# Kernel optimization log

Hardware: AMD Instinct MI355X
Metric: run time of the kernel (lower is better)

Reference implementation:

```python
"""Hybrid bidirectional encoder trunk: 4 layers of a Hymba-style parallel-head-group block.

Per layer (pre-RMSNorm, plain residual adds):
  x = x + 1/2 * SwiGLU_1(RMSNorm(x))                      (macaron half-step FFN, before mixing)
  h = RMSNorm(x); [v_pool | q | k | v] = h @ W_in          (ONE combined input projection)
     head group A (256 ch, 4 channel groups): multi-scale centred mean pooling (2/4/8/16) minus token,
                                              per-group linear map, per-channel scale
     head group B (768 ch, 12 heads x 64): partial-rotary dilated sliding-window attention, every head runs
                                              the (128,1),(512,4),(2048,16) branches, merged by softmax denominators
  x = x + concat(A, B) @ W_out                             (ONE output projection)
  x = x + 1/2 * SwiGLU_2(RMSNorm(x))                      (macaron half-step FFN, after mixing)
Final RMSNorm.

Inputs : x (BATCH, SEQ, D_MODEL) float32, positions (BATCH, SEQ) int32, per-layer stacked weights.
Output : (BATCH, SEQ, D_MODEL).
"""
import jax, jax.numpy as jnp
from jax import lax
import numpy as np

D_MODEL = 1024
BATCH = 8
SEQ = 2048
DEPTH = 4

MIX_WIDTH = D_MODEL
POOL_WIDTH = MIX_WIDTH // 4
POOL_WINDOWS = (2, 4, 8, 16)
POOL_GROUPS = len(POOL_WINDOWS)
POOL_GROUP_DIM = POOL_WIDTH // POOL_GROUPS
HEAD_DIM = 64
ATTN_WIDTH = MIX_WIDTH - POOL_WIDTH
N_HEADS = ATTN_WIDTH // HEAD_DIM
DILATED_PATTERNS = ((128, 1), (512, 4), (2048, 16))
ROPE_THETA = 500000.0
ROPE_DIM = HEAD_DIM // 4
D_FF = 2816
IN_PROJ_WIDTH = POOL_WIDTH + 3 * ATTN_WIDTH
NORM_EPS = 1e-6
MASK_VALUE = -1e30


def rmsnorm(x, g):
    xf = x.astype(jnp.float32)
    y = xf * lax.rsqrt(jnp.mean(xf * xf, axis=-1, keepdims=True) + NORM_EPS)
    return (y * g.astype(jnp.float32)).astype(x.dtype)


def swiglu(h, w_gate, w_up, w_down):
    return (jax.nn.silu(h @ w_gate) * (h @ w_up)) @ w_down


def rope_tables(positions):
    inv_freq = ROPE_THETA ** (-jnp.arange(0, ROPE_DIM, 2, dtype=jnp.float32) / ROPE_DIM)
    ang = positions.astype(jnp.float32)[..., None] * inv_freq
    return jnp.cos(ang)[:, :, None, :], jnp.sin(ang)[:, :, None, :]


def apply_partial_rope(t, cos, sin):
    tf = t.astype(jnp.float32)
    half = ROPE_DIM // 2
    t1, t2, rest = tf[..., :half], tf[..., half:ROPE_DIM], tf[..., ROPE_DIM:]
    rot = jnp.concatenate([t1 * cos - t2 * sin, t2 * cos + t1 * sin, rest], axis=-1)
    return rot.astype(t.dtype)


def multiscale_pool(v, pool_w, pool_scale):
    """v (B, S, POOL_WIDTH). Channel group g: centred mean over POOL_WINDOWS[g] positions
    (offsets -w/2 .. w/2-1, clipped at the borders, averaged over valid positions) minus the token,
    then per-group linear map and per-channel scale."""
    B, S, _ = v.shape
    vf = v.astype(jnp.float32).reshape(B, S, POOL_GROUPS, POOL_GROUP_DIM)
    cs = jnp.pad(lax.cumsum(vf, axis=1), ((0, 0), (1, 0), (0, 0), (0, 0)))
    pos = jnp.arange(S)
    means = []
    for g, w in enumerate(POOL_WINDOWS):
        lo = jnp.maximum(pos - w // 2, 0)
        hi = jnp.minimum(pos + w - 1 - w // 2, S - 1)
        cnt = (hi - lo + 1).astype(jnp.float32)
        means.append((cs[:, hi + 1, g] - cs[:, lo, g]) / cnt[None, :, None])
    pooled = jnp.stack(means, axis=2)
    diff = (pooled - vf).astype(v.dtype)
    y = jnp.einsum('bsgc,gcd->bsgd', diff, pool_w).reshape(B, S, POOL_WIDTH)
    return y * pool_scale


def dilated_branch(q, k, v, window, dilation):
    """Bidirectional dilated sliding window: query i attends to i + dilation*m, |m| <= window/(2*dilation).
    Keys are gathered by stride via the residue-class reshape (i = t*dilation + r), then a banded
    block sweep on the compressed sequence. Returns unnormalised numerator (B,S,H,Dh), row max (B,S,H),
    softmax denominator (B,S,H), all float32."""
    B, S, H, Dh = q.shape
    half = window // (2 * dilation)
    blk = half
    L = S // dilation
    nb = -(-L // blk)
    Lp = nb * blk

    def to_compressed(t):
        t = t.astype(jnp.float32).reshape(B, L, dilation, H, Dh)
        return jnp.pad(t, ((0, 0), (0, Lp - L), (0, 0), (0, 0), (0, 0)))

    def band(t):
        tp = jnp.pad(t, ((0, 0), (blk, blk), (0, 0), (0, 0), (0, 0)))
        tp = tp.reshape(B, nb + 2, blk, dilation, H, Dh)
        return jnp.concatenate([tp[:, :-2], tp[:, 1:-1], tp[:, 2:]], axis=2)

    qb = to_compressed(q).reshape(B, nb, blk, dilation, H, Dh)
    kb = band(to_compressed(k))
    vb = band(to_compressed(v))

    t_idx = jnp.arange(nb)[:, None] * blk + jnp.arange(blk)[None, :]
    j_idx = jnp.arange(nb)[:, None] * blk - blk + jnp.arange(3 * blk)[None, :]
    jj = j_idx[:, None, :]
    valid = (jnp.abs(jj - t_idx[:, :, None]) <= half) & (jj >= 0) & (jj < L)

    scale = 1.0 / np.sqrt(Dh)
    s = jnp.einsum('bnqrhd,bnkrhd->bnrhqk', qb, kb) * scale
    s = jnp.where(valid[None, :, None, None], s, MASK_VALUE)
    m = jnp.max(s, axis=-1, keepdims=True)
    p = jnp.exp(s - m)
    denom = jnp.sum(p, axis=-1)
    num = jnp.einsum('bnrhqk,bnkrhd->bnqrhd', p, vb)

    num = num.reshape(B, Lp, dilation, H, Dh)[:, :L].reshape(B, S, H, Dh)

    def stat_back(t):
        t = jnp.transpose(t, (0, 1, 4, 2, 3)).reshape(B, Lp, dilation, H)
        return t[:, :L].reshape(B, S, H)

    return num, stat_back(m[..., 0]), stat_back(denom)


def dilated_mixture_attention(q, k, v):
    """LongNet mixture of dilations: each head runs every (window, dilation) branch; branch outputs are
    combined with weights proportional to their softmax denominators (stable form via common max)."""
    branches = [dilated_branch(q, k, v, w, d) for (w, d) in DILATED_PATTERNS]
    m_all = jnp.stack([b[1] for b in branches], axis=0)
    wts = jnp.exp(m_all - jnp.max(m_all, axis=0, keepdims=True))
    num = sum(wts[i][..., None] * branches[i][0] for i in range(len(branches)))
    den = sum(wts[i] * branches[i][2] for i in range(len(branches)))
    return (num / den[..., None]).astype(q.dtype)


def setup_inputs(seed: int = 0) -> dict:
    key = jax.random.key(seed)
    ks = jax.random.split(key, 20)
    f32 = jnp.float32

    def normal(k, shape, fan_in):
        return jax.random.normal(k, shape, f32) * (fan_in ** -0.5)

    def gain(k, shape):
        return jnp.ones(shape, f32) + 0.02 * jax.random.normal(k, shape, f32)

    x = jax.random.normal(ks[0], (BATCH, SEQ, D_MODEL), f32)
    start = jax.random.randint(ks[1], (BATCH, 1), 0, 4096, dtype=jnp.int32)
    positions = start + jnp.arange(SEQ, dtype=jnp.int32)[None, :]
    return {
        "x": x,
        "positions": positions,
        "ffn1_norm": gain(ks[2], (DEPTH, D_MODEL)),
        "ffn1_w_gate": normal(ks[3], (DEPTH, D_MODEL, D_FF), D_MODEL),
        "ffn1_w_up": normal(ks[4], (DEPTH, D_MODEL, D_FF), D_MODEL),
        "ffn1_w_down": normal(ks[5], (DEPTH, D_FF, D_MODEL), D_FF),
        "mix_norm": gain(ks[6], (DEPTH, D_MODEL)),
        "w_in": normal(ks[7], (DEPTH, D_MODEL, IN_PROJ_WIDTH), D_MODEL),
        "pool_w": normal(ks[8], (DEPTH, POOL_GROUPS, POOL_GROUP_DIM, POOL_GROUP_DIM), POOL_GROUP_DIM),
        "pool_scale": gain(ks[9], (DEPTH, POOL_WIDTH)),
        "w_out": normal(ks[10], (DEPTH, MIX_WIDTH, D_MODEL), MIX_WIDTH),
        "ffn2_norm": gain(ks[11], (DEPTH, D_MODEL)),
        "ffn2_w_gate": normal(ks[12], (DEPTH, D_MODEL, D_FF), D_MODEL),
        "ffn2_w_up": normal(ks[13], (DEPTH, D_MODEL, D_FF), D_MODEL),
        "ffn2_w_down": normal(ks[14], (DEPTH, D_FF, D_MODEL), D_FF),
        "final_norm": gain(ks[15], (D_MODEL,)),
    }


def reference(x, positions, ffn1_norm, ffn1_w_gate, ffn1_w_up, ffn1_w_down, mix_norm, w_in,
              pool_w, pool_scale, w_out, ffn2_norm, ffn2_w_gate, ffn2_w_up, ffn2_w_down, final_norm):
    B, S, _ = x.shape
    cos, sin = rope_tables(positions)
    for l in range(DEPTH):
        x = x + 0.5 * swiglu(rmsnorm(x, ffn1_norm[l]), ffn1_w_gate[l], ffn1_w_up[l], ffn1_w_down[l])

        h = rmsnorm(x, mix_norm[l])
        proj = h @ w_in[l]
        v_pool = proj[..., :POOL_WIDTH]
        q = proj[..., POOL_WIDTH:POOL_WIDTH + ATTN_WIDTH].reshape(B, S, N_HEADS, HEAD_DIM)
        k = proj[..., POOL_WIDTH + ATTN_WIDTH:POOL_WIDTH + 2 * ATTN_WIDTH].reshape(B, S, N_HEADS, HEAD_DIM)
        v = proj[..., POOL_WIDTH + 2 * ATTN_WIDTH:].reshape(B, S, N_HEADS, HEAD_DIM)

        y_pool = multiscale_pool(v_pool, pool_w[l], pool_scale[l])
        q = apply_partial_rope(q, cos, sin)
        k = apply_partial_rope(k, cos, sin)
        y_attn = dilated_mixture_attention(q, k, v).reshape(B, S, ATTN_WIDTH)

        mixed = jnp.concatenate([y_pool.astype(x.dtype), y_attn.astype(x.dtype)], axis=-1)
        x = x + mixed @ w_out[l]

        x = x + 0.5 * swiglu(rmsnorm(x, ffn2_norm[l]), ffn2_w_gate[l], ffn2_w_up[l], ffn2_w_down[l])
    return rmsnorm(x, final_norm)
```

## Files before the change

kernel.hip:

```cpp
#include <hip/hip_runtime.h>
#include <hip/hip_cooperative_groups.h>
#include <cstdio>
#include <cstdint>
#include <cmath>
namespace cg = cooperative_groups;
namespace pg8 {
#define PG8_LAS __attribute__((address_space(3)))
typedef unsigned short bf16_t;
typedef short bf16x8 __attribute__((ext_vector_type(8)));
typedef float f32x4 __attribute__((ext_vector_type(4)));
typedef unsigned u32x4 __attribute__((ext_vector_type(4)));
constexpr int BM = 256, BK = 64, HALF = 128, HTB = HALF * BK * 2  , STAGE_BYTES = 8 * HTB, NXCD = 8, WGM = 8;

__host__ __device__ __forceinline__ int lds_byte(int r, int c) { const int st = (r >> 4) * 2 + (c >> 5), rr = r & 15, cc = c & 31, ob = rr * 64 + cc * 2; return st * 1024 + (ob ^ (((ob >> 9) & 1) << 5)); }
__host__ __device__ __forceinline__ void stage_rc(int b, int& R, int& C) { const int st = b / 1024, sb = b % 1024, swz = sb ^ (((sb >> 9) & 1) << 5); R = (st >> 1) * 16 + swz / 64; C = (st & 1) * 32 + (swz % 64) / 2; }
__host__ __device__ __forceinline__ int perm32(int rho) { const int n = rho >> 4, i = rho & 15; return 8 * (i >> 2) + 4 * n + (i & 3); }

struct Unit { int pm, pn, par, roff; };
struct Gemm { const bf16_t* A; const bf16_t* Bt; int M, N, K, nkt; };

struct StaticOrder {
    int nM, nN, nwg, G, c, imax;
    __host__ __device__ void init(int M, int N, int G_, int c_) { nM = M / BM; nN = N / BM; nwg = nM * nN; G = G_; c = c_; imax = 1 << 30; }
    __host__ __device__ void decode(long L, Unit& u) const {
// ... 117 lines not shown
            for (int b = 0; b < 2; ++b)
#pragma unroll
                for (int m = 0; m < 4; ++m)
#pragma unroll
                    for (int n = 0; n < 2; ++n) acc[a][b][m][n] = (f32x4){0.f, 0.f, 0.f, 0.f};
        cur = nxt; cA = nA; cB = nB; ++ui;
        if constexpr (ALIGN_EPI) { if (wr == 1) PG8_BAR; }
    }
    PG8_WAIT_V(0);
    if constexpr (!ALIGN_EPI) { if (wr == 0) PG8_BAR; }
    PG8_BAR;
    if constexpr (Epi::AFTER_DRAIN) { E.fused(acc, cur, wr, wc, fr, fq, lds, wid, lane); S.done(cur); }
#undef PG8_SA
#undef PG8_SB
#undef PG8_STAGE
#undef PG8_LDA
#undef PG8_LDB
#undef PG8_MMA
#undef PG8_WAIT_V
#undef PG8_WAIT_L
#undef PG8_BAR
#undef PG8_SCHED
}
}

constexpr int DM = 1024, BATCH = 8, SEQ = 2048, DEPTH = 4, M = BATCH * SEQ;
constexpr int DFF = 2816, NGU = 2 * DFF, NIN = 2560, AW = 768, PWD = 256, NH = 12, HD = 64;
constexpr float NORM_EPS = 1e-6f;
constexpr float QSCALE = 0.125f * 1.4426950408889634f;

#define GAS __attribute__((address_space(1)))
#define LAS __attribute__((address_space(3)))
typedef unsigned short bf16_t;
typedef unsigned u32x4 __attribute__((ext_vector_type(4)));
typedef unsigned u32x2 __attribute__((ext_vector_type(2)));
typedef float f32x4 __attribute__((ext_vector_type(4)));
typedef float f32x16 __attribute__((ext_vector_type(16)));
typedef short bf16x8 __attribute__((ext_vector_type(8)));
typedef short s16x4 __attribute__((ext_vector_type(4)));

constexpr size_t MiB = 1u << 20;
constexpr size_t W_GU = (size_t)NGU * DM * 2, W_D = (size_t)DM * DFF * 2, W_IN = (size_t)NIN * DM * 2, W_OUT = (size_t)DM * DM * 2;
constexpr size_t LW_GU1 = 0, LW_D1 = LW_GU1 + W_GU, LW_IN = LW_D1 + W_D, LW_OUT = LW_IN + W_IN, LW_GU2 = LW_OUT + W_OUT, LW_D2 = LW_GU2 + W_GU, LW_SIZE = LW_D2 + W_D;
static_assert(LW_SIZE == 40 * MiB, "per-layer weight block");
constexpr size_t WS_W = 0;
constexpr size_t WS_XB = 160 * MiB;
constexpr size_t WS_A = 192 * MiB;
__host__ __device__ constexpr size_t off_q(int b) { return WS_A + (size_t)b * 8 * MiB; }
__host__ __device__ constexpr size_t off_vp(int b) { return WS_A + 4 * MiB + (size_t)b * 10 * MiB; }
__host__ __device__ constexpr size_t off_k(int b) { return WS_A + 5 * MiB + (size_t)b * 8 * MiB; }
__host__ __device__ constexpr size_t off_v(int b) { return WS_A + 8 * MiB + (size_t)b * 8 * MiB; }
__host__ __device__ constexpr size_t off_mix(int b) { return WS_A + (size_t)b * 7 * MiB; }
constexpr size_t WS_O = 280 * MiB;
constexpr size_t WS_STAT = 360 * MiB;
constexpr size_t WS_SSQ = 365 * MiB;
constexpr size_t WS_ROPE = 366 * MiB;
constexpr size_t WS_CTL = 367 * MiB, CTL_BYTES = 32768;
constexpr size_t WS_END = 368 * MiB;
__device__ __forceinline__ bf16_t* o_base(unsigned char* ws, unsigned char* dout, int br, int b) { return br < 2 ? (bf16_t*)(ws + WS_O) + (size_t)br * M * AW : (bf16_t*)(dout + (size_t)b * 5 * MiB); }
static_assert((size_t)M * DFF * 2 <= 88 * MiB && (size_t)3 * M * NH * 2 * 4 <= 5 * MiB, "ws map");

struct Args {
    const float* x; const int* pos;
    const float *n1, *g1, *u1, *d1, *nm, *win, *pw, *ps, *wout, *n2, *g2, *u2, *d2, *nf;
    float* out; unsigned char* ws;
    float inv_freq[8];
    int never, pad;
};

namespace epi {
using pg8::Unit; using pg8::BM; using pg8::HALF;
__device__ __forceinline__ float rinv_of(const float* P, int row) {
    const f32x4* p = (const f32x4*)(P + (size_t)row * 16);
    const f32x4 a = p[0], b = p[1], c = p[2], d = p[3];
    const float s = ((a[0] + a[1]) + (a[2] + a[3])) + ((b[0] + b[1]) + (b[2] + b[3])) + ((c[0] + c[1]) + (c[2] + c[3])) + ((d[0] + d[1]) + (d[2] + d[3]));
    return __builtin_amdgcn_rsqf(s * (1.0f / DM) + NORM_EPS);
}
template <class Base> struct RinvOrder : Base {
    const float* P; LAS float* tab;
    __device__ __forceinline__ void a_ready(const Unit& u) const { int t = threadIdx.x; asm volatile("" : "+v"(t)); if (t < 256 - u.roff) tab[u.par * 256 + t] = rinv_of(P, u.pm * BM + u.roff + t); }
};
__device__ __forceinline__ float silu_mul(float g, float u) {
    const float e = __builtin_amdgcn_exp2f(-1.4426950408889634f * g);
    return g * __builtin_amdgcn_rcpf(1.0f + e) * u;
}
template <int NAI> struct EpiSwiGLU {
    static constexpr bool PERM = true, AFTER_DRAIN = false;
    bf16_t* O; const LAS float* tab;
    __device__ __forceinline__ void operator()(const f32x4 (&acc)[2][2][4][2], const Unit& u, int wr, int wc, int fr, int fq) const {
        const int row0 = u.pm * BM + u.roff + wr * 64 + fr, col0 = u.pn * HALF + wc * 32 + 8 * fq;
#pragma unroll
        for (int ai = 0; ai < NAI; ++ai)
#pragma unroll
            for (int m = 0; m < 4; ++m) {
                const int row = row0 + ai * HALF + m * 16; const float ri = tab[u.par * 256 + ai * HALF + wr * 64 + m * 16 + fr];
                const f32x4 g0 = acc[ai][0][m][0] * ri, g1 = acc[ai][0][m][1] * ri, u0 = acc[ai][1][m][0] * ri, u1 = acc[ai][1][m][1] * ri;
                u32x4 w;
                w.x = pg8::cvt_pk_bf16(silu_mul(g0[0], u0[0]), silu_mul(g0[1], u0[1])); w.y = pg8::cvt_pk_bf16(silu_mul(g0[2], u0[2]), silu_mul(g0[3], u0[3]));
                w.z = pg8::cvt_pk_bf16(silu_mul(g1[0], u1[0]), silu_mul(g1[1], u1[1])); w.w = pg8::cvt_pk_bf16(silu_mul(g1[2], u1[2]), silu_mul(g1[3], u1[3]));
                *(u32x4*)(O + (size_t)row * DFF + col0) = w;
                if (m & 1) asm volatile("" ::: "memory");
            }
    }
};
struct EpiResid {
    static constexpr bool PERM = true, AFTER_DRAIN = false;
// ... 38 lines not shown
            u32x4 w; w.x = pg8::cvt_pk_bf16(a[0], a[1]); w.y = pg8::cvt_pk_bf16(a[2], a[3]); w.z = pg8::cvt_pk_bf16(b[0], b[1]); w.w = pg8::cvt_pk_bf16(b[2], b[3]);
            *(u32x4*)(XH + (size_t)row * DM + col0 + bj * HALF) = w;
            ss += (a[0] * a[0] + a[1] * a[1]) + (a[2] * a[2] + a[3] * a[3]) + (b[0] * b[0] + b[1] * b[1]) + (b[2] * b[2] + b[3] * b[3]);
        }
        ss += __shfl_xor(ss, 16); ss += __shfl_xor(ss, 32);
        if (fq == 0) P[(size_t)row * 16 + u.pn * 4 + wc] = ss;
    }
};
template <int NAI> struct EpiProj {
    static constexpr bool PERM = true, AFTER_DRAIN = false;
    bf16_t *VP, *Q, *K, *V; const LAS float* tab; const float* CS;
    __device__ __forceinline__ void operator()(const f32x4 (&acc)[2][2][4][2], const Unit& u, int wr, int wc, int fr, int fq) const {
        const int pn = u.pn;
        bf16_t* dst; int ld, cb;
        if (pn == 0) { dst = VP; ld = PWD; cb = 0; } else if (pn < 4) { dst = Q; ld = AW; cb = (pn - 1) * 256; } else if (pn < 7) { dst = K; ld = AW; cb = (pn - 4) * 256; } else { dst = V; ld = AW; cb = (pn - 7) * 256; }
        const bool ropetile = (pn >= 1 && pn <= 6);
        const bool ropelane = ropetile && !(wc & 1) && (fq < 2);
        const float sgn = (fq == 0) ? -1.f : 1.f;
        const float qs = (pn >= 1 && pn < 4) ? QSCALE : 1.f;
        const int row0 = u.pm * BM + u.roff + wr * 64 + fr, col0 = cb + wc * 32 + 8 * fq;
#pragma unroll
        for (int ai = 0; ai < NAI; ++ai)
#pragma unroll
            for (int m = 0; m < 4; ++m) {
                const int row = row0 + ai * HALF + m * 16; const float ri = tab[u.par * 256 + ai * HALF + wr * 64 + m * 16 + fr];
                f32x4 c0 = {1.f, 1.f, 1.f, 1.f}, c1 = c0, s0 = {0.f, 0.f, 0.f, 0.f}, s1 = s0;
                if (ropelane) { const f32x4* cs = (const f32x4*)(CS + (size_t)row * 16); c0 = cs[0]; c1 = cs[1]; s0 = cs[2]; s1 = cs[3]; }
#pragma unroll
                for (int bj = 0; bj < 2; ++bj) {
                    f32x4 v0 = acc[ai][bj][m][0] * ri, v1 = acc[ai][bj][m][1] * ri;
                    if (ropetile) {
                        f32x4 p0, p1;
#pragma unroll
                        for (int j = 0; j < 4; ++j) { p0[j] = __shfl_xor(v0[j], 16); p1[j] = __shfl_xor(v1[j], 16); }
                        if (ropelane) { v0 = v0 * c0 + p0 * s0 * sgn; v1 = v1 * c1 + p1 * s1 * sgn; }
                    }
                    v0 = v0 * qs; v1 = v1 * qs;
                    u32x4 w; w.x = pg8::cvt_pk_bf16(v0[0], v0[1]); w.y = pg8::cvt_pk_bf16(v0[2], v0[3]); w.z = pg8::cvt_pk_bf16(v1[0], v1[1]); w.w = pg8::cvt_pk_bf16(v1[2], v1[3]);
                    *(u32x4*)(dst + (size_t)row * ld + col0 + bj * HALF) = w;
                }
                if (m & 1) asm volatile("" ::: "memory");
            }
    }
};
}

namespace att {
constexpr int NSLOT = 448, KCS = NSLOT * 16 + 16, VDS = NSLOT * 64 + 64;
constexpr int L_K = 0, L_V = 8 * KCS, L_WS = L_V + 2 * VDS, L_OST = L_WS + 8 * 256, L_END = L_OST + 8 * 4096;
static_assert(L_END <= 149760, "attention LDS");
__device__ __forceinline__ int crow(int r, int hi) { return (r & 3) + 8 * (r >> 2) + 4 * hi; }
__device__ __forceinline__ s16x4 vtr(const LAS unsigned char* p) { return __builtin_bit_cast(s16x4, __builtin_amdgcn_ds_read_tr16_b64_v4i16((LAS s16x4*)p)); }
struct UD { int b, h, br, u; };
__device__ __forceinline__ UD decode(int uidg) { UD x; x.u = uidg & 7; x.br = (uidg >> 3) % 3; const int bh = uidg / 24; x.b = bh / NH; x.h = bh % NH; return x; }

__device__ __forceinline__ void load_kv(u32x4 (&val)[14], const UD& x, const unsigned char* ws, int tid) {
    const int br = x.br, u = x.u, sub = tid & 15, s0 = tid >> 4;
    const bf16_t* base = (const bf16_t*)(ws + ((sub < 8) ? off_k(x.b) : off_v(x.b))) + (size_t)x.b * SEQ * AW + x.h * HD + (sub & 7) * 8;
    if (br < 2) {
        const int d = (br == 0) ? 1 : 4, L = SEQ / d, T0 = (br == 0) ? 256 * u : 256 * (u & 1), cls = (br == 0) ? 0 : (u >> 1);
        const int k0 = T0 - 64 + s0;
        const bf16_t* p0 = base + ((long)k0 * d + cls) * AW; const long stride = (long)32 * d * AW;
#pragma unroll
        for (int i = 0; i < 14; ++i) { const int key = k0 + 32 * i; val[i] = (u32x4){0u, 0u, 0u, 0u};
            if ((i < 12) && (key >= 0) && (key < L)) val[i] = *(const u32x4*)(p0 + i * stride); }
    } else {
        const bf16_t* pa = base + ((long)(s0 - 64) * 16 + 2 * u) * AW; const bf16_t* pb = base + ((long)s0 * 16 + 2 * u + 1) * AW; const long stride = (long)32 * 16 * AW;
#pragma unroll
        for (int i = 0; i < 14; ++i) { val[i] = (u32x4){0u, 0u, 0u, 0u};
            if (i < 8) { const int key = s0 + 32 * i - 64; if ((key >= 0) && (key < 128)) val[i] = *(const u32x4*)(pa + i * stride); }
            else if (i < 12) val[i] = *(const u32x4*)(pb + (i - 8) * stride); }
    }
}
__device__ __forceinline__ void store_kv(LAS unsigned char* lds, const u32x4 (&val)[14], int tid) {
#pragma unroll
    for (int i = 0; i < 14; ++i) {
        const int piece = tid + 512 * i, slot = piece >> 4, sub = piece & 15;
        const int off = (sub < 8) ? (L_K + sub * KCS + slot * 16) : (L_V + ((sub - 8) >> 2) * VDS + slot * 64 + ((sub - 8) & 3) * 16);
        *(LAS u32x4*)(lds + off) = val[i];
    }
}
__device__ __forceinline__ void wave_geo(const UD& x, int wid, int& d, int& L, int& cls, int& t0, int& sbase) {
    const int br = x.br, u = x.u; d = (br == 0) ? 1 : (br == 1) ? 4 : 16; L = SEQ / d;
    if (br < 2) { const int T0 = (br == 0) ? 256 * u : 256 * (u & 1); cls = (br == 0) ? 0 : (u >> 1); t0 = T0 + 32 * wid; sbase = 32 * wid; }
    else { const int hw = wid >> 2; cls = 2 * u + hw; t0 = 32 * (wid & 3); sbase = 192 * hw + 32 * (wid & 3); }
}
__device__ __forceinline__ void load_q(bf16x8 (&qr)[4], const UD& x, const unsigned char* ws, int wid, int r32, int hi) {
    int d, L, cls, t0, sbase; wave_geo(x, wid, d, L, cls, t0, sbase);
    const bf16_t* Qb = (const bf16_t*)(ws + off_q(x.b));
    const size_t qtok = (size_t)x.b * SEQ + (size_t)(t0 + r32) * d + cls;
#pragma unroll
    for (int d0 = 0; d0 < 4; ++d0) qr[d0] = *(const bf16x8*)(Qb + qtok * AW + x.h * HD + d0 * 16 + hi * 8);
}
__device__ __forceinline__ void compute_a(LAS unsigned char* lds, const UD& x, const bf16x8 (&qr)[4], int wid, int lane, u32x4 (&pw)[10], float& mx_o, float& l_o) {
    const int r32 = lane & 31, hi = lane >> 5;
    int d, L, cls, t0, sbase; wave_geo(x, wid, d, L, cls, t0, sbase);
    f32x16 s[5];
#pragma unroll
    for (int ht = 0; ht < 5; ++ht) {
        const LAS unsigned char* kb = lds + L_K + hi * KCS + (sbase + 32 * ht + r32) * 16;
        f32x16 a = {};
#pragma unroll
        for (int d0 = 0; d0 < 4; ++d0) { const bf16x8 kf = *(const LAS bf16x8*)(kb + d0 * 2 * KCS); a = __builtin_amdgcn_mfma_f32_32x32x16_bf16(kf, qr[d0], a, 0, 0, 0); }
        s[ht] = a;
    }
    {
        const int dq = r32 - 4 * hi;
#pragma unroll
        for (int r = 0; r < 16; ++r) { const int cr = (r & 3) + 8 * (r >> 2); s[0][r] = (cr >= dq) ? s[0][r] : -INFINITY; s[4][r] = (cr <= dq) ? s[4][r] : -INFINITY; }
        if (t0 < 64) {
#pragma unroll
            for (int r = 0; r < 16; ++r) s[0][r] = -INFINITY;
            if (t0 < 32) {
#pragma unroll
                for (int r = 0; r < 16; ++r) s[1][r] = -INFINITY;
            }
        }
        if (t0 + 96 > L) {
#pragma unroll
            for (int r = 0; r < 16; ++r) s[4][r] = -INFINITY;
            if (t0 + 64 > L) {
#pragma unroll
                for (int r = 0; r < 16; ++r) s[3][r] = -INFINITY;
            }
        }
    }
    float mx = s[2][0];
#pragma unroll
    for (int ht = 0; ht < 5; ++ht)
#pragma unroll
        for (int r = 0; r < 16; ++r) mx = fmaxf(mx, s[ht][r]);
    mx = fmaxf(mx, __shfl_xor(mx, 32));
    float lsum = 0.f;
#pragma unroll
    for (int ht = 0; ht < 5; ++ht)
#pragma unroll
        for (int r = 0; r < 16; ++r) { const float p = __builtin_amdgcn_exp2f(s[ht][r] - mx); s[ht][r] = p; lsum += p; }
    lsum += __shfl_xor(lsum, 32);
#pragma unroll
    for (int g = 0; g < 10; ++g) {
        const int ht = g >> 1, rb = (g & 1) * 8;
        pw[g].x = pg8::cvt_pk_bf16(s[ht][rb + 0], s[ht][rb + 1]); pw[g].y = pg8::cvt_pk_bf16(s[ht][rb + 2], s[ht][rb + 3]); pw[g].z = pg8::cvt_pk_bf16(s[ht][rb + 4], s[ht][rb + 5]); pw[g].w = pg8::cvt_pk_bf16(s[ht][rb + 6], s[ht][rb + 7]);
    }
    mx_o = mx; l_o = lsum;
}
__device__ __forceinline__ void compute_b(LAS unsigned char* lds, const UD& x, unsigned char* ws, unsigned char* dout, int wid, int lane, const u32x4 (&pw)[10], float mx, float lsum) {
    const int r32 = lane & 31, hi = lane >> 5;
    int d, L, cls, t0, sbase; wave_geo(x, wid, d, L, cls, t0, sbase);
    const size_t tokb = (size_t)x.b * SEQ;
    const size_t qtok = tokb + (size_t)(t0 + r32) * d + cls;
    f32x16 o[2]; o[0] = f32x16{}; o[1] = f32x16{};
    const int vlane = ((lane >> 4) & 1) * 32 + (lane & 3) * 8 + (4 * hi + ((lane & 15) >> 2)) * 64;
#pragma unroll
    for (int g = 0; g < 10; ++g) {
        const bf16x8 pa = __builtin_bit_cast(bf16x8, pw[g]);
#pragma unroll
        for (int d0 = 0; d0 < 2; ++d0) {
            const LAS unsigned char* vp = lds + L_V + d0 * VDS + (sbase + 16 * g) * 64 + vlane;
            const s16x4 lo = vtr(vp), hh = vtr(vp + 512);
            const bf16x8 vf = (bf16x8){lo[0], lo[1], lo[2], lo[3], hh[0], hh[1], hh[2], hh[3]};
            o[d0] = __builtin_amdgcn_mfma_f32_32x32x16_bf16(pa, vf, o[d0], 0, 0, 0);
        }
    }
    LAS float* wsf = (LAS float*)(lds + L_WS + wid * 256);
    LAS bf16_t* stg = (LAS bf16_t*)(lds + L_OST + wid * 4096);
    if (hi == 0) {
        wsf[r32] = lsum;
        float* st = (float*)(ws + WS_STAT) + (((size_t)x.br * M + qtok) * NH + x.h) * 2; st[0] = mx; st[1] = lsum;
    }
    asm volatile("s_waitcnt lgkmcnt(0)" ::: "memory");
#pragma unroll
    for (int r = 0; r < 16; ++r) {
        const int qrow = crow(r, hi); const float rl = __builtin_amdgcn_rcpf(wsf[qrow]);
        const unsigned a = pg8::cvt_pk_bf16(o[0][r] * rl, o[1][r] * rl);
        stg[qrow * 64 + r32] = (bf16_t)(a & 0xffffu); stg[qrow * 64 + 32 + r32] = (bf16_t)(a >> 16);
    }
    asm volatile("s_waitcnt lgkmcnt(0)" ::: "memory");
    bf16_t* Ob = o_base(ws, dout, x.br, x.b);
#pragma unroll
    for (int i = 0; i < 4; ++i) {
        const int row = i * 8 + (lane >> 3), ch = lane & 7;
        const u32x4 v = *(const LAS u32x4*)(stg + row * 64 + ch * 8);
        *(u32x4*)(Ob + (tokb + (size_t)(t0 + row) * d + cls) * AW + x.h * HD + ch * 8) = v;
    }
}
__device__ __forceinline__ void phase(LAS unsigned char* lds, unsigned char* ws, unsigned char* dout, int first, int step, int limit) {
    int tid_ = threadIdx.x; asm volatile("" : "+v"(tid_));
    const int tid = tid_, lane = tid & 63; const int wid = __builtin_amdgcn_readfirstlane(tid >> 6);
    if (first >= limit) return;
    u32x4 val[14];
    load_kv(val, decode(first), ws, tid);
    for (int uid = first; uid < limit; uid += step) {
        const UD x = decode(uid);
        bf16x8 qr[4]; load_q(qr, x, ws, wid, lane & 31, lane >> 5);
        store_kv(lds, val, tid);
        __syncthreads();
        u32x4 pw[10]; float mx, lsum;
        compute_a(lds, x, qr, wid, lane, pw, mx, lsum);
        if (uid + step < limit) load_kv(val, decode(uid + step), ws, tid);
        compute_b(lds, x, ws, dout, wid, lane, pw, mx, lsum);
        __syncthreads();
    }
}
}

__device__ __forceinline__ float bf2f(unsigned short h) { return __uint_as_float((unsigned)h << 16); }
__device__ __forceinline__ float wave_sum(float v) {
#pragma unroll
    for (int o = 1; o < 64; o <<= 1) v += __shfl_xor(v, o);
    return v;
}
__device__ __forceinline__ unsigned f2bf(float f) { unsigned u = __float_as_uint(f); return (u + 0x7fffu + ((u >> 16) & 1u)) >> 16; }
__device__ __forceinline__ unsigned pk2(float lo, float hi) { return f2bf(lo) | (f2bf(hi) << 16); }

struct TrItem { const float* W; const float* gain; bf16_t* WT; int N, k0, n0, ldw, drow0; };
__device__ __forceinline__ void tr_load(f32x4 (&v)[16], const TrItem& t, int lane) {
    const int kr = lane >> 4, nc = 4 * (lane & 15);
#pragma unroll
    for (int i = 0; i < 16; ++i) v[i] = *(const f32x4*)(t.W + (size_t)(t.k0 + 4 * i + kr) * t.N + t.n0 + nc);
}
__device__ __forceinline__ void tr_finish(const f32x4 (&v)[16], const TrItem& t, LAS float* scr, int lane) {
    const int kr = lane >> 4, nc = 4 * (lane & 15);
#pragma unroll
    for (int i = 0; i < 16; ++i) { const int kk = 4 * i + kr; const float gg = t.gain ? t.gain[t.k0 + kk] : 1.f; LAS float* s = scr + kk * 65 + nc;
        s[0] = v[i][0] * gg; s[1] = v[i][1] * gg; s[2] = v[i][2] * gg; s[3] = v[i][3] * gg; }
    asm volatile("s_waitcnt lgkmcnt(0)" ::: "memory");
    const int c = lane & 7;
#pragma unroll
    for (int j = 0; j < 8; ++j) { const int n = (lane >> 3) + 8 * j; const LAS float* s = scr + (8 * c) * 65 + n;
        u32x4 o; o.x = pk2(s[0 * 65], s[1 * 65]); o.y = pk2(s[2 * 65], s[3 * 65]); o.z = pk2(s[4 * 65], s[5 * 65]); o.w = pk2(s[6 * 65], s[7 * 65]);
        *(u32x4*)(t.WT + (size_t)(t.drow0 + n) * t.ldw + t.k0 + 8 * c) = o; }
    asm volatile("s_waitcnt lgkmcnt(0)" ::: "memory");
}
constexpr int I_G = 16 * 44, I_D = 44 * 16, I_IN = 16 * 40, I_O = 12 * 16, I_LAYER = 6 * I_G + I_IN + I_O;
static_assert(I_G == I_D, "item counts");
__device__ __forceinline__ TrItem tr_decode(const Args& a, int it) {
    TrItem t; const int l = it / I_LAYER; int r = it % I_LAYER;
    unsigned char* wl = a.ws + WS_W + (size_t)l * LW_SIZE;
    if (r < 6 * I_G) {
        const int seg = r / I_G; r = r % I_G;
        const int ffn = seg / 3, kind = seg % 3;
        if (kind < 2) {
            t.W = (kind == 0 ? (ffn ? a.g2 : a.g1) : (ffn ? a.u2 : a.u1)) + (size_t)l * DM * DFF; t.gain = (ffn ? a.n2 : a.n1) + (size_t)l * DM;
            t.WT = (bf16_t*)(wl + (ffn ? LW_GU2 : LW_GU1)); t.N = DFF; t.ldw = DM;
            const int kb = r / 44, nb = r % 44; t.k0 = 64 * kb; t.n0 = 64 * nb; t.drow0 = 256 * (t.n0 / 128) + 128 * kind + (t.n0 % 128);
        } else {
            t.W = (ffn ? a.d2 : a.d1) + (size_t)l * DFF * DM; t.gain = nullptr; t.WT = (bf16_t*)(wl + (ffn ? LW_D2 : LW_D1)); t.N = DM; t.ldw = DFF;
            const int kb = r / 16, nb = r % 16; t.k0 = 64 * kb; t.n0 = 64 * nb; t.drow0 = 64 * nb;
        }
    } else if (r < 6 * I_G + I_IN) {
        r -= 6 * I_G; const int kb = r / 40, nb = r % 40;
        t.W = a.win + (size_t)l * DM * NIN; t.gain = a.nm + (size_t)l * DM; t.WT = (bf16_t*)(wl + LW_IN); t.N = NIN; t.ldw = DM; t.k0 = 64 * kb; t.n0 = 64 * nb; t.drow0 = 64 * nb;
    } else {
// ... 68 lines not shown
    unsigned char* ws = a.ws;
    const float* __restrict__ ST = (const float*)(ws + WS_STAT);
    const int g = lane >> 4, hw = 1 << g;
    for (int tokp = tok0 + gw; tokp < tok0 + ntok; tokp += 2 * NGW) {
        u32x2 vv[2][16], me[2]; int cnt[2]; float mm[2][2][3], ll[2][2][3]; u32x4 ov[2][2][3];
#pragma unroll
        for (int q = 0; q < 2; ++q) {
            const int tok = (tokp + q * NGW < tok0 + ntok) ? tokp + q * NGW : tokp;
            const int bb = tok >> 11, s = tok & (SEQ - 1);
            const bf16_t* base = (const bf16_t*)(ws + off_vp(bb)) + (size_t)(tok - s) * PWD + 4 * lane;
            cnt[q] = 0;
#pragma unroll
            for (int jj = 0; jj < 16; ++jj) { const int j = s - hw + jj; const bool ok = (jj < 2 * hw) && (j >= 0) && (j < SEQ);
                vv[q][jj] = (u32x2){0u, 0u}; if (ok) vv[q][jj] = *(const u32x2*)(base + (size_t)j * PWD); cnt[q] += ok ? 1 : 0; }
            me[q] = *(const u32x2*)(base + (size_t)s * PWD);
#pragma unroll
            for (int it = 0; it < 2; ++it) {
                const int chunk = (it * 64 + lane < 96) ? it * 64 + lane : 95, h = chunk >> 3;
#pragma unroll
                for (int i = 0; i < 3; ++i) { const float* st = ST + (((size_t)i * M + tok) * NH + h) * 2; mm[q][it][i] = st[0]; ll[q][it][i] = st[1]; ov[q][it][i] = *(const u32x4*)(o_base(ws, (unsigned char*)a.out, i, bb) + (size_t)tok * AW + chunk * 8); }
            }
        }
#pragma unroll
        for (int q = 0; q < 2; ++q) {
            const int tok = (tokp + q * NGW < tok0 + ntok) ? tokp + q * NGW : tokp;
            bf16_t* MIX = (bf16_t*)(ws + off_mix(tok >> 11));
            float s0 = 0.f, s1 = 0.f, s2 = 0.f, s3 = 0.f;
#pragma unroll
            for (int jj = 0; jj < 16; ++jj) { s0 += __uint_as_float(vv[q][jj].x << 16); s1 += __uint_as_float(vv[q][jj].x & 0xffff0000u); s2 += __uint_as_float(vv[q][jj].y << 16); s3 += __uint_as_float(vv[q][jj].y & 0xffff0000u); }
            const float rc = 1.0f / (float)cnt[q];
            u32x2 w2; w2.x = pk2(s0 * rc - __uint_as_float(me[q].x << 16), s1 * rc - __uint_as_float(me[q].x & 0xffff0000u)); w2.y = pk2(s2 * rc - __uint_as_float(me[q].y << 16), s3 * rc - __uint_as_float(me[q].y & 0xffff0000u));
            *(u32x2*)(MIX + (size_t)tok * DM + 4 * lane) = w2;
#pragma unroll
            for (int it = 0; it < 2; ++it) {
                const int chunk = it * 64 + lane;
                float mxx = fmaxf(fmaxf(mm[q][it][0], mm[q][it][1]), mm[q][it][2]);
                float wgt[3], den = 0.f;
#pragma unroll
                for (int i = 0; i < 3; ++i) { wgt[i] = __builtin_amdgcn_exp2f(mm[q][it][i] - mxx) * ll[q][it][i]; den += wgt[i]; }
                const float rd = 1.0f / den;
                float acc[8] = {0.f, 0.f, 0.f, 0.f, 0.f, 0.f, 0.f, 0.f};
#pragma unroll
                for (int i = 0; i < 3; ++i) { const u32x4 v = ov[q][it][i]; const float wi = wgt[i] * rd;
                    acc[0] += wi * __uint_as_float(v.x << 16); acc[1] += wi * __uint_as_float(v.x & 0xffff0000u); acc[2] += wi * __uint_as_float(v.y << 16); acc[3] += wi * __uint_as_float(v.y & 0xffff0000u);
                    acc[4] += wi * __uint_as_float(v.z << 16); acc[5] += wi * __uint_as_float(v.z & 0xffff0000u); acc[6] += wi * __uint_as_float(v.w << 16); acc[7] += wi * __uint_as_float(v.w & 0xffff0000u); }
                u32x4 w; w.x = pk2(acc[0], acc[1]); w.y = pk2(acc[2], acc[3]); w.z = pk2(acc[4], acc[5]); w.w = pk2(acc[6], acc[7]);
                if (chunk < 96) *(u32x4*)(MIX + (size_t)tok * DM + PWD + chunk * 8) = w;
            }
        }
    }
}

__device__ __forceinline__ void final_norm(const Args& a, int wv0, int nwv, int tok0, int ntok) {
    const int tid = threadIdx.x, lane = tid & 63, wave = __builtin_amdgcn_readfirstlane(tid >> 6);
    const int gw = wv0 + wave, NGW = nwv;
    const f32x4* gr = (const f32x4*)a.nf + lane;
    const bf16_t* XH = (const bf16_t*)(a.ws + WS_XB);
    for (int mp = tok0 + gw; mp < tok0 + ntok; mp += 2 * NGW) {
        u32x2 hh[2][4];
#pragma unroll
        for (int q = 0; q < 2; ++q) { const int m = (mp + q * NGW < tok0 + ntok) ? mp + q * NGW : mp; const u32x2* ph = (const u32x2*)(XH + (size_t)m * DM) + lane;
#pragma unroll
            for (int j = 0; j < 4; ++j) hh[q][j] = ph[64 * j]; }
        f32x4 v[2][4]; float ri[2];
#pragma unroll
        for (int q = 0; q < 2; ++q) { float s = 0.f;
#pragma unroll
            for (int j = 0; j < 4; ++j) { const u32x2 h = hh[q][j];
                v[q][j] = (f32x4){__uint_as_float(h.x << 16), __uint_as_float(h.x & 0xffff0000u), __uint_as_float(h.y << 16), __uint_as_float(h.y & 0xffff0000u)};
                s += (v[q][j][0] * v[q][j][0] + v[q][j][1] * v[q][j][1]) + (v[q][j][2] * v[q][j][2] + v[q][j][3] * v[q][j][3]); }
            ri[q] = 1.0f / sqrtf(wave_sum(s) * (1.0f / DM) + NORM_EPS); }
#pragma unroll
        for (int q = 0; q < 2; ++q) { if (q == 1 && mp + NGW >= tok0 + ntok) break; const int m = mp + q * NGW; f32x4* xr = (f32x4*)(a.out + (size_t)m * DM) + lane;
#pragma unroll
            for (int j = 0; j < 4; ++j) xr[64 * j] = v[q][j] * ri[q] * gr[64 * j]; }
    }
}

#define XB_TMO      128
#define XB_XCNT(j)  (256  + 64 * (j))
#define XB_XSUB(j)  (1280 + 64 * (j))
#define XB_XGEN(j)  (2304 + 64 * (j))
#define XB_TOP      3328
#define XB_TOPGEN   3392
#define XCD_BAR_WORDS 3456
#define XB_SPIN_CAP (1u << 18)

__device__ __forceinline__ unsigned xb_ld(unsigned* p)              { return __hip_atomic_load(p, __ATOMIC_RELAXED, __HIP_MEMORY_SCOPE_AGENT); }
__device__ __forceinline__ unsigned xb_add(unsigned* p, unsigned v) { return __hip_atomic_fetch_add(p, v, __ATOMIC_RELAXED, __HIP_MEMORY_SCOPE_AGENT); }
__device__ __forceinline__ unsigned xb_xcc_id() { return (unsigned)__builtin_amdgcn_s_getreg((3 << 11) | 20) & 0xFu; }
#define XB_SPIN(cond, bar) do { unsigned _sp = 0; while (cond) { __builtin_amdgcn_s_sleep(1); \
    if ((++_sp & 255u) == 0u) { if (xb_ld(&(bar)[XB_TMO])) break; if (_sp > XB_SPIN_CAP) { atomicAdd(&(bar)[XB_TMO], 1u); break; } } } } while (0)

struct XcdBarrier {
    unsigned* bar; unsigned x;
    volatile LAS unsigned* st;
};

__device__ __forceinline__ XcdBarrier xcd_barrier_post(unsigned* bar, volatile LAS unsigned* st) {
    XcdBarrier b; b.bar = bar; b.x = xb_xcc_id(); b.st = st;
    if (threadIdx.x == 0) (void)xb_add(&bar[XB_XCNT(b.x)], 1u);
    return b;
}
__device__ __forceinline__ void xcd_barrier_complete(unsigned* bar, unsigned x, unsigned& nloc, unsigned& nx) {
    const unsigned G = gridDim.x * gridDim.y * gridDim.z;
    unsigned sum, cnt, mine, sp = 0u;
    for (;;) {
// ... 64 lines not shown
    LAS unsigned char* lds = (LAS unsigned char*)lds_raw;
    cg::grid_group grid = cg::this_grid();
    const int G = gridDim.x;
    const int vcu0 = (G % 8 == 0) ? ((int)blockIdx.x % 8) * (G / 8) + (int)blockIdx.x / 8 : (int)blockIdx.x;
    unsigned char* ws = a.ws;
    unsigned* ctl = (unsigned*)(ws + WS_CTL);
    bf16_t* XB = (bf16_t*)(ws + WS_XB); bf16_t* ACT = (bf16_t*)(ws + WS_A); float* P = (float*)(ws + WS_SSQ); float* CS = (float*)(ws + WS_ROPE);

    LAS float* RT = (LAS float*)(lds + 149760);
    volatile LAS unsigned* BST = (volatile LAS unsigned*)(lds + 149760 + 2048);
    const unsigned xcc = xb_xcc_id();
    if (threadIdx.x == 0) { BST[0] = 0u; BST[1] = 0u; BST[2] = xb_add(&ctl[XL_RANK(xcc)], 1u); BST[3] = 0u; }
    __syncthreads();
    const XcdBarrier bar = xcd_barrier_post(ctl, BST);
    if (a.never) grid.sync();
    prologue(a, lds, vcu0, G);
    xcd_barrier(bar);
    if (threadIdx.x == 0) {
        bool ok = (G == 256);
        for (unsigned j = 0; j < 16; ++j) { const unsigned cnt = xb_ld(&ctl[XB_XCNT(j)]); ok = ok && (cnt == (j < 8 ? 32u : 0u)); }
        BST[3] = (ok && xb_ld(&ctl[XB_TMO]) == 0u) ? 1u : 0u;
    }
    __syncthreads();
    const bool local = BST[3] != 0u;
    const int rank = (int)BST[2];
    const int bx = local ? rank * 8 + (int)xcc : (int)blockIdx.x;
    const int wv0 = local ? rank * 8 : vcu0 * 8, nwv = local ? 256 : G * 8, tok0 = local ? (int)xcc * SEQ : 0, ntok = local ? SEQ : M;
#define SEAM() do { if (local) local_barrier(ctl, xcc); else xcd_barrier(bar); } while (0)
    for (int st = 0; st < 3 * DEPTH; ++st) {
        const int l = st / 3, kind = st % 3;
        unsigned char* wl = ws + WS_W + (size_t)l * LW_SIZE;
        asm volatile("" : "+s"(wl));
        if (kind != 1) {
            const bf16_t* Wgu = (const bf16_t*)(wl + (kind ? LW_GU2 : LW_GU1)); const bf16_t* Wd = (const bf16_t*)(wl + (kind ? LW_D2 : LW_D1));
            { pg8::Gemm g{XB, Wgu, M, NGU, DM}; epi::RinvOrder<pg8::StaticOrder> S; S.init(M, NGU, G, bx); S.P = P; S.tab = RT;
              const int nfull = S.nwg / G; const bool split = false && (S.nwg - nfull * G) * 2 == G && (G % 16 == 0);
              if (split) S.imax = nfull;
              { epi::EpiSwiGLU<2> E{ACT, RT}; pg8::gemm_phase<epi::EpiSwiGLU<2>, epi::RinvOrder<pg8::StaticOrder>, true, true>(lds, g, S, E); }
              if (split) { epi::RinvOrder<pg8::HalfOrder> H; H.init(M, NGU, G, bx); H.nfull = nfull; H.P = P; H.tab = RT; epi::EpiSwiGLU<1> E{ACT, RT};
                pg8::gemm_phase<epi::EpiSwiGLU<1>, epi::RinvOrder<pg8::HalfOrder>, true, true, true>(lds, g, H, E); } }
            SEAM();
            { pg8::Gemm g{ACT, Wd, M, DM, DFF}; pg8::StaticOrder S; S.init(M, DM, G, bx); epi::EpiResid E{st == 0 ? a.x : nullptr, XB, P, 0.5f};
              pg8::gemm_phase<epi::EpiResid, pg8::StaticOrder, true, true>(lds, g, S, E); }
            SEAM();
        } else {
            { pg8::Gemm g{XB, (const bf16_t*)(wl + LW_IN), M, NIN, DM}; epi::RinvOrder<pg8::StaticOrder> S; S.init(M, NIN, G, bx); S.P = P; S.tab = RT; const int bb = bx & 7;
              const int nfull = S.nwg / G; const bool split = false && (S.nwg - nfull * G) * 2 == G && (G % 16 == 0);
              if (split) S.imax = nfull;
              bf16_t* vp_ = (bf16_t*)(ws + off_vp(bb)); bf16_t* q_ = (bf16_t*)(ws + off_q(bb)); bf16_t* k_ = (bf16_t*)(ws + off_k(bb)); bf16_t* v_ = (bf16_t*)(ws + off_v(bb));
              { epi::EpiProj<2> E{vp_, q_, k_, v_, RT, CS}; pg8::gemm_phase<epi::EpiProj<2>, epi::RinvOrder<pg8::StaticOrder>, true, true>(lds, g, S, E); }
              if (split) { epi::RinvOrder<pg8::HalfOrder> H; H.init(M, NIN, G, bx); H.nfull = nfull; H.P = P; H.tab = RT; epi::EpiProj<1> E{vp_, q_, k_, v_, RT, CS};
                pg8::gemm_phase<epi::EpiProj<1>, epi::RinvOrder<pg8::HalfOrder>, true, true, true>(lds, g, H, E); } }
            SEAM();
            if (local) att::phase(lds, ws, (unsigned char*)a.out, (int)xcc * NH * 24 + rank, 32, ((int)xcc + 1) * NH * 24); else att::phase(lds, ws, (unsigned char*)a.out, bx, G, BATCH * NH * 24);
            SEAM();
            combine_phase(a, wv0, nwv, tok0, ntok);
            SEAM();
            { pg8::Gemm g{(const bf16_t*)(ws + off_mix(bx & 7)), (const bf16_t*)(wl + LW_OUT), M, DM, DM}; pg8::StaticOrder S; S.init(M, DM, G, bx); epi::EpiResid E{nullptr, XB, P, 1.0f};
              pg8::gemm_phase<epi::EpiResid, pg8::StaticOrder, true, true>(lds, g, S, E); }
            SEAM();
        }
    }
    final_norm(a, wv0, nwv, tok0, ntok);
}

extern "C" void kernel_launch(void* const* d_in, const int* in_sizes, int n_in, void* d_out, int out_size, void* d_ws, size_t ws_size, hipStream_t stream) {
    static int grid = 0;
    if (grid == 0) {
        if (n_in != 16 || in_sizes[0] != M * DM || out_size != M * DM || ws_size < WS_END) { fprintf(stderr, "kernel_launch: unexpected shapes (n_in %d in0 %d out %d ws %zu)\n", n_in, n_in > 0 ? in_sizes[0] : -1, out_size, ws_size); grid = -1; return; }
        int dev = 0, cus = 0, per_cu = 0;
        if (hipGetDevice(&dev) != hipSuccess || hipDeviceGetAttribute(&cus, hipDeviceAttributeMultiprocessorCount, dev) != hipSuccess) { grid = -1; return; }
        if (hipFuncSetAttribute((const void*)fwd, hipFuncAttributeMaxDynamicSharedMemorySize, LDS_BYTES) != hipSuccess) { fprintf(stderr, "kernel_launch: hipFuncSetAttribute failed\n"); grid = -1; return; }
        if (hipOccupancyMaxActiveBlocksPerMultiprocessor(&per_cu, (const void*)fwd, 512, LDS_BYTES) != hipSuccess || per_cu < 1) fprintf(stderr, "kernel_launch: occupancy query says %d\n", per_cu);
        (void)hipGetLastError();
        grid = cus;
    }
    if (grid < 0) return;
    if (hipMemsetAsync((char*)d_ws + WS_CTL, 0, CTL_BYTES, stream) != hipSuccess) { fprintf(stderr, "kernel_launch: memset failed\n"); return; }
    Args a{};
    a.x = (const float*)d_in[0]; a.pos = (const int*)d_in[1];
    a.n1 = (const float*)d_in[2]; a.g1 = (const float*)d_in[3]; a.u1 = (const float*)d_in[4]; a.d1 = (const float*)d_in[5];
    a.nm = (const float*)d_in[6]; a.win = (const float*)d_in[7]; a.pw = (const float*)d_in[8]; a.ps = (const float*)d_in[9]; a.wout = (const float*)d_in[10];
    a.n2 = (const float*)d_in[11]; a.g2 = (const float*)d_in[12]; a.u2 = (const float*)d_in[13]; a.d2 = (const float*)d_in[14]; a.nf = (const float*)d_in[15];
    a.out = (float*)d_out; a.ws = (unsigned char*)d_ws;
    for (int i = 0; i < 8; ++i) a.inv_freq[i] = (float)pow(500000.0, -(double)i / 8.0);
    void* args[] = {&a};
    hipError_t e = hipLaunchCooperativeKernel((const void*)fwd, dim3(grid), dim3(512), args, LDS_BYTES, stream);
    if (e != hipSuccess) fprintf(stderr, "cooperative launch failed: %s (grid %d)\n", hipGetErrorString(e), grid);
}
```

Measured before the change: 3.079 ms.

## Fuse branch merge and pooling into a second attention pass for the 128-window branch

The attention phase is split into two passes. The first runs the two dilated branches (512/4 and 2048/16). The second runs the 128-window branch and, in its epilogue, merges all three branch outputs using their softmax max/sum stats, computes the multiscale pooling for the first four heads, and writes the mixed buffer directly. This removes the separate combine phase and the store and reload of branch-0 output. The cost is an extra grid-wide barrier between the passes, and the pooling work lands on only the h<4 units, which adds load imbalance.

```diff
diff --git a/kernel.hip b/kernel.hip
--- a/kernel.hip
+++ b/kernel.hip
@@ -193,6 +193,7 @@
 __host__ __device__ constexpr size_t off_v(int b) { return WS_A + 8 * MiB + (size_t)b * 8 * MiB; }
 __host__ __device__ constexpr size_t off_mix(int b) { return WS_A + (size_t)b * 7 * MiB; }
 constexpr size_t WS_O = 280 * MiB;
+constexpr size_t WS_MIXN = 328 * MiB;
 constexpr size_t WS_STAT = 360 * MiB;
 constexpr size_t WS_SSQ = 365 * MiB;
 constexpr size_t WS_ROPE = 366 * MiB;
@@ -337,7 +338,7 @@
 __device__ __forceinline__ int crow(int r, int hi) { return (r & 3) + 8 * (r >> 2) + 4 * hi; }
 __device__ __forceinline__ s16x4 vtr(const LAS unsigned char* p) { return __builtin_bit_cast(s16x4, __builtin_amdgcn_ds_read_tr16_b64_v4i16((LAS s16x4*)p)); }
 struct UD { int b, h, br, u; };
-__device__ __forceinline__ UD decode(int uidg) { UD x; x.u = uidg & 7; x.br = (uidg >> 3) % 3; const int bh = uidg / 24; x.b = bh / NH; x.h = bh % NH; return x; }
+template <int MODE> __device__ __forceinline__ UD decode(int j) { UD x; x.u = j & 7; int bh; if (MODE == 1) { bh = j >> 4; x.br = 1 + ((j >> 3) & 1); } else { bh = j >> 3; x.br = 0; } x.b = bh / NH; x.h = bh % NH; return x; }
 
 __device__ __forceinline__ void load_kv(u32x4 (&val)[14], const UD& x, const unsigned char* ws, int tid) {
     const int br = x.br, u = x.u, sub = tid & 15, s0 = tid >> 4;
@@ -429,7 +430,7 @@
     }
     mx_o = mx; l_o = lsum;
 }
-__device__ __forceinline__ void compute_b(LAS unsigned char* lds, const UD& x, unsigned char* ws, unsigned char* dout, int wid, int lane, const u32x4 (&pw)[10], float mx, float lsum) {
+template <bool MERGE> __device__ __forceinline__ void compute_b(LAS unsigned char* lds, const UD& x, unsigned char* ws, unsigned char* dout, int wid, int lane, const u32x4 (&pw)[10], float mx, float lsum) {
     const int r32 = lane & 31, hi = lane >> 5;
     int d, L, cls, t0, sbase; wave_geo(x, wid, d, L, cls, t0, sbase);
     const size_t tokb = (size_t)x.b * SEQ;
@@ -451,7 +452,8 @@
     LAS bf16_t* stg = (LAS bf16_t*)(lds + L_OST + wid * 4096);
     if (hi == 0) {
         wsf[r32] = lsum;
-        float* st = (float*)(ws + WS_STAT) + (((size_t)x.br * M + qtok) * NH + x.h) * 2; st[0] = mx; st[1] = lsum;
+        if (MERGE) wsf[32 + r32] = mx;
+        else { float* st = (float*)(ws + WS_STAT) + (((size_t)x.br * M + qtok) * NH + x.h) * 2; st[0] = mx; st[1] = lsum; }
     }
     asm volatile("s_waitcnt lgkmcnt(0)" ::: "memory");
 #pragma unroll
@@ -461,29 +463,85 @@
         stg[qrow * 64 + r32] = (bf16_t)(a & 0xffffu); stg[qrow * 64 + 32 + r32] = (bf16_t)(a >> 16);
     }
     asm volatile("s_waitcnt lgkmcnt(0)" ::: "memory");
-    bf16_t* Ob = o_base(ws, dout, x.br, x.b);
-#pragma unroll
-    for (int i = 0; i < 4; ++i) {
-        const int row = i * 8 + (lane >> 3), ch = lane & 7;
-        const u32x4 v = *(const LAS u32x4*)(stg + row * 64 + ch * 8);
-        *(u32x4*)(Ob + (tokb + (size_t)(t0 + row) * d + cls) * AW + x.h * HD + ch * 8) = v;
-    }
-}
-__device__ __forceinline__ void phase(LAS unsigned char* lds, unsigned char* ws, unsigned char* dout, int first, int step, int limit) {
+    if (!MERGE) {
+        bf16_t* Ob = o_base(ws, dout, x.br, x.b);
+#pragma unroll
+        for (int i = 0; i < 4; ++i) {
+            const int row = i * 8 + (lane >> 3), ch = lane & 7;
+            const u32x4 v = *(const LAS u32x4*)(stg + row * 64 + ch * 8);
+            *(u32x4*)(Ob + (tokb + (size_t)(t0 + row) * d + cls) * AW + x.h * HD + ch * 8) = v;
+        }
+    } else {
+        const float* ST = (const float*)(ws + WS_STAT); bf16_t* MIX = (bf16_t*)(ws + WS_MIXN);
+#pragma unroll
+        for (int i0 = 0; i0 < 4; i0 += 2) {
+            u32x4 o1[2], o2[2]; float m1[2], l1[2], m2[2], l2[2];
+#pragma unroll
+            for (int ii = 0; ii < 2; ++ii) {
+                const int row = (i0 + ii) * 8 + (lane >> 3), ch = lane & 7; const size_t tok = tokb + (size_t)(t0 + row);
+                const float* s1 = ST + (((size_t)1 * M + tok) * NH + x.h) * 2; const float* s2 = ST + (((size_t)2 * M + tok) * NH + x.h) * 2;
+                m1[ii] = s1[0]; l1[ii] = s1[1]; m2[ii] = s2[0]; l2[ii] = s2[1];
+                o1[ii] = *(const u32x4*)(o_base(ws, dout, 1, x.b) + tok * AW + x.h * HD + ch * 8); o2[ii] = *(const u32x4*)(o_base(ws, dout, 2, x.b) + tok * AW + x.h * HD + ch * 8);
+            }
+#pragma unroll
+            for (int ii = 0; ii < 2; ++ii) {
+                const int row = (i0 + ii) * 8 + (lane >> 3), ch = lane & 7; const size_t tok = tokb + (size_t)(t0 + row);
+                const u32x4 v0 = *(const LAS u32x4*)(stg + row * 64 + ch * 8);
+                const float m0 = wsf[32 + row], l0 = wsf[row];
+                const float mxx = fmaxf(fmaxf(m0, m1[ii]), m2[ii]);
+                float w0 = __builtin_amdgcn_exp2f(m0 - mxx) * l0, w1 = __builtin_amdgcn_exp2f(m1[ii] - mxx) * l1[ii], w2 = __builtin_amdgcn_exp2f(m2[ii] - mxx) * l2[ii];
+                const float rd = 1.0f / (w0 + w1 + w2); w0 *= rd; w1 *= rd; w2 *= rd;
+                const u32x4 a1 = o1[ii], a2 = o2[ii];
+                u32x4 w;
+                w.x = pg8::cvt_pk_bf16(w0 * __uint_as_float(v0.x << 16) + w1 * __uint_as_float(a1.x << 16) + w2 * __uint_as_float(a2.x << 16), w0 * __uint_as_float(v0.x & 0xffff0000u) + w1 * __uint_as_float(a1.x & 0xffff0000u) + w2 * __uint_as_float(a2.x & 0xffff0000u));
+                w.y = pg8::cvt_pk_bf16(w0 * __uint_as_float(v0.y << 16) + w1 * __uint_as_float(a1.y << 16) + w2 * __uint_as_float(a2.y << 16), w0 * __uint_as_float(v0.y & 0xffff0000u) + w1 * __uint_as_float(a1.y & 0xffff0000u) + w2 * __uint_as_float(a2.y & 0xffff0000u));
+                w.z = pg8::cvt_pk_bf16(w0 * __uint_as_float(v0.z << 16) + w1 * __uint_as_float(a1.z << 16) + w2 * __uint_as_float(a2.z << 16), w0 * __uint_as_float(v0.z & 0xffff0000u) + w1 * __uint_as_float(a1.z & 0xffff0000u) + w2 * __uint_as_float(a2.z & 0xffff0000u));
+                w.w = pg8::cvt_pk_bf16(w0 * __uint_as_float(v0.w << 16) + w1 * __uint_as_float(a1.w << 16) + w2 * __uint_as_float(a2.w << 16), w0 * __uint_as_float(v0.w & 0xffff0000u) + w1 * __uint_as_float(a1.w & 0xffff0000u) + w2 * __uint_as_float(a2.w & 0xffff0000u));
+                *(u32x4*)(MIX + tok * DM + PWD + x.h * HD + ch * 8) = w;
+            }
+        }
+        if (x.h < 4) {
+            const int g = x.h, hw = 1 << g;
+            const bf16_t* VP = (const bf16_t*)(ws + off_vp(x.b));
+#pragma unroll 1
+            for (int p = 0; p < 8; ++p) {
+                const int s = t0 + 4 * p + (lane >> 4);
+                const bf16_t* base = VP + tokb * PWD + g * 64 + 4 * (lane & 15);
+                float s0 = 0.f, s1 = 0.f, s2 = 0.f, s3 = 0.f; int cnt = 0;
+                const u32x2 me = *(const u32x2*)(base + (size_t)s * PWD);
+#pragma unroll
+                for (int j0 = 0; j0 < 16; j0 += 8) {
+                    if (j0 < 2 * hw) {
+                        u32x2 vv[8];
+#pragma unroll
+                        for (int jj = 0; jj < 8; ++jj) { const int j = s - hw + j0 + jj; const bool ok = (j0 + jj < 2 * hw) && (j >= 0) && (j < SEQ);
+                            vv[jj] = (u32x2){0u, 0u}; if (ok) vv[jj] = *(const u32x2*)(base + (size_t)j * PWD); cnt += ok ? 1 : 0; }
+#pragma unroll
+                        for (int jj = 0; jj < 8; ++jj) { s0 += __uint_as_float(vv[jj].x << 16); s1 += __uint_as_float(vv[jj].x & 0xffff0000u); s2 += __uint_as_float(vv[jj].y << 16); s3 += __uint_as_float(vv[jj].y & 0xffff0000u); }
+                    }
+                }
+                const float rc = 1.0f / (float)cnt;
+                u32x2 w2; w2.x = pg8::cvt_pk_bf16(s0 * rc - __uint_as_float(me.x << 16), s1 * rc - __uint_as_float(me.x & 0xffff0000u)); w2.y = pg8::cvt_pk_bf16(s2 * rc - __uint_as_float(me.y << 16), s3 * rc - __uint_as_float(me.y & 0xffff0000u));
+                *(u32x2*)(MIX + (tokb + (size_t)s) * DM + g * 64 + 4 * (lane & 15)) = w2;
+            }
+        }
+    }
+}
+template <int MODE> __device__ __forceinline__ void phase(LAS unsigned char* lds, unsigned char* ws, unsigned char* dout, int first, int step, int limit) {
     int tid_ = threadIdx.x; asm volatile("" : "+v"(tid_));
     const int tid = tid_, lane = tid & 63; const int wid = __builtin_amdgcn_readfirstlane(tid >> 6);
     if (first >= limit) return;
     u32x4 val[14];
-    load_kv(val, decode(first), ws, tid);
+    load_kv(val, decode<MODE>(first), ws, tid);
     for (int uid = first; uid < limit; uid += step) {
-        const UD x = decode(uid);
+        const UD x = decode<MODE>(uid);
         bf16x8 qr[4]; load_q(qr, x, ws, wid, lane & 31, lane >> 5);
         store_kv(lds, val, tid);
         __syncthreads();
         u32x4 pw[10]; float mx, lsum;
         compute_a(lds, x, qr, wid, lane, pw, mx, lsum);
-        if (uid + step < limit) load_kv(val, decode(uid + step), ws, tid);
-        compute_b(lds, x, ws, dout, wid, lane, pw, mx, lsum);
+        if (uid + step < limit) load_kv(val, decode<MODE>(uid + step), ws, tid);
+        compute_b<MODE == 2>(lds, x, ws, dout, wid, lane, pw, mx, lsum);
         __syncthreads();
     }
 }
@@ -658,7 +716,8 @@
 }
 
 __device__ __forceinline__ void final_norm(const Args& a, int wv0, int nwv, int tok0, int ntok) {
-    const int tid = threadIdx.x, lane = tid & 63, wave = __builtin_amdgcn_readfirstlane(tid >> 6);
+    int tid_ = threadIdx.x; asm volatile("" : "+v"(tid_));
+    const int tid = tid_, lane = tid & 63, wave = __builtin_amdgcn_readfirstlane(tid >> 6);
     const int gw = wv0 + wave, NGW = nwv;
     const f32x4* gr = (const f32x4*)a.nf + lane;
     const bf16_t* XH = (const bf16_t*)(a.ws + WS_XB);
@@ -829,11 +888,11 @@
               if (split) { epi::RinvOrder<pg8::HalfOrder> H; H.init(M, NIN, G, bx); H.nfull = nfull; H.P = P; H.tab = RT; epi::EpiProj<1> E{vp_, q_, k_, v_, RT, CS};
                 pg8::gemm_phase<epi::EpiProj<1>, epi::RinvOrder<pg8::HalfOrder>, true, true, true>(lds, g, H, E); } }
             SEAM();
-            if (local) att::phase(lds, ws, (unsigned char*)a.out, (int)xcc * NH * 24 + rank, 32, ((int)xcc + 1) * NH * 24); else att::phase(lds, ws, (unsigned char*)a.out, bx, G, BATCH * NH * 24);
+            if (local) att::phase<1>(lds, ws, (unsigned char*)a.out, (int)xcc * NH * 16 + rank, 32, ((int)xcc + 1) * NH * 16); else att::phase<1>(lds, ws, (unsigned char*)a.out, bx, G, BATCH * NH * 16);
             SEAM();
-            combine_phase(a, wv0, nwv, tok0, ntok);
+            if (local) att::phase<2>(lds, ws, (unsigned char*)a.out, (int)xcc * NH * 8 + rank, 32, ((int)xcc + 1) * NH * 8); else att::phase<2>(lds, ws, (unsigned char*)a.out, bx, G, BATCH * NH * 8);
             SEAM();
-            { pg8::Gemm g{(const bf16_t*)(ws + off_mix(bx & 7)), (const bf16_t*)(wl + LW_OUT), M, DM, DM}; pg8::StaticOrder S; S.init(M, DM, G, bx); epi::EpiResid E{nullptr, XB, P, 1.0f};
+            { pg8::Gemm g{(const bf16_t*)(ws + WS_MIXN), (const bf16_t*)(wl + LW_OUT), M, DM, DM}; pg8::StaticOrder S; S.init(M, DM, G, bx); epi::EpiResid E{nullptr, XB, P, 1.0f};
               pg8::gemm_phase<epi::EpiResid, pg8::StaticOrder, true, true>(lds, g, S, E); }
             SEAM();
         }
```

Result: faster. 2.997 ms (-2.7%).
